# Performance work log

Measured on AMD Instinct MI355X. Metric: run time of the kernel, lower is better.

## Reference

```python
import math
import jax, jax.numpy as jnp
from jax import lax
import numpy as np

D_MODEL = 2048
BATCH = 2
SEQ = 4096
DEPTH = 1

GRID_W = 64
CTX_LEN = 256
N_ADA = 9
D_FF = 5632
SSM_WIDTH = 1024
SSM_GROUP = 16
SSM_GROUPS = SSM_WIDTH // SSM_GROUP
SSM_STATE = 64
RET_HEADS = 8
RET_DK = 128
RET_DV = 256
RET_QK_WIDTH = RET_HEADS * RET_DK
RET_V_WIDTH = RET_HEADS * RET_DV
RET_CHUNK = 128
ROPE_BASE = 10000.0
NORM_EPS = 1e-6
MIX_SPLITS = (SSM_WIDTH, RET_QK_WIDTH, RET_QK_WIDTH, RET_V_WIDTH, RET_V_WIDTH, D_MODEL, D_MODEL)
MIX_IN_WIDTH = sum(MIX_SPLITS)


def rmsnorm(h, g):
    hf = h.astype(jnp.float32)
    hf = hf * lax.rsqrt(jnp.mean(hf * hf, axis=-1, keepdims=True) + NORM_EPS)
    return (hf * g.astype(jnp.float32)).astype(h.dtype)


def head_rmsnorm(o):
    of = o.astype(jnp.float32)
    return of * lax.rsqrt(jnp.mean(of * of, axis=-1, keepdims=True) + NORM_EPS)


def ada_pre(h, ada, i, g):
    return rmsnorm(h, g) * (1.0 + ada[:, :, 3 * i + 1]) + ada[:, :, 3 * i]


def ada_post(h, out, ada, i, g, res_w):
    return (h + res_w * ada[:, :, 3 * i + 2] * rmsnorm(out, g)).astype(h.dtype)


def swiglu(h, w_in, w_out):
    gt, up = jnp.split(h @ w_in, 2, axis=-1)
    return (jax.nn.silu(gt) * up) @ w_out


def _flip(t, axis, rev):
    return jnp.flip(t, axis=axis) if rev else t


def rope_1d(t, pos):
    half = t.shape[-1] // 2
    inv = ROPE_BASE ** (-jnp.arange(half, dtype=jnp.float32) / half)
    ang = pos.astype(jnp.float32)[:, None] * inv
    cos = jnp.cos(ang).astype(t.dtype)
    sin = jnp.sin(ang).astype(t.dtype)
    t1, t2 = t[..., :half], t[..., half:]
    return jnp.concatenate([t1 * cos - t2 * sin, t1 * sin + t2 * cos], axis=-1)


def rope_2d(t, row, col):
    half = t.shape[-1] // 2
    return jnp.concatenate([rope_1d(t[..., :half], row), rope_1d(t[..., half:], col)], axis=-1)


def split_heads(t, dh):
    b, l, _ = t.shape
    return t.reshape(b, l, -1, dh).transpose(0, 2, 1, 3)


def merge_heads(o):
    b, h, l, dh = o.shape
    return o.transpose(0, 2, 1, 3).reshape(b, l, h * dh)


def complex_affine_combine(e1, e2):
    a1r, a1i, b1r, b1i = e1
    a2r, a2i, b2r, b2i = e2
    ar = a2r * a1r - a2i * a1i
    ai = a2r * a1i + a2i * a1r
    br = a2r * b1r - a2i * b1i + b2r
    bi = a2r * b1i + a2i * b1r + b2i
    return ar, ai, br, bi


def s5_scan(u, lam_re, lam_im, log_step, b_re, b_im, c_re, c_im, h0_re, h0_im, with_output):
    f32 = jnp.float32
    lam_re, lam_im = lam_re.astype(f32), lam_im.astype(f32)
    b_re, b_im = b_re.astype(f32), b_im.astype(f32)
    step = jnp.exp(log_step.astype(f32))[:, None]
    mag = jnp.exp(lam_re * step)
    a_re, a_im = mag * jnp.cos(lam_im * step), mag * jnp.sin(lam_im * step)
    den = lam_re * lam_re + lam_im * lam_im
    num_re, num_im = a_re - 1.0, a_im
    k_re = (num_re * lam_re + num_im * lam_im) / den
    k_im = (num_im * lam_re - num_re * lam_im) / den
    bb_re = k_re[..., None] * b_re - k_im[..., None] * b_im
    bb_im = k_re[..., None] * b_im + k_im[..., None] * b_re
    x_re = jnp.einsum('blgc,gpc->lbgp', u, bb_re)
    x_im = jnp.einsum('blgc,gpc->lbgp', u, bb_im)
    x_re = x_re.at[0].add(a_re * h0_re - a_im * h0_im)
    x_im = x_im.at[0].add(a_re * h0_im + a_im * h0_re)
    seq_len = u.shape[1]
    ar = jnp.broadcast_to(a_re, (seq_len, 1) + a_re.shape)
    ai = jnp.broadcast_to(a_im, (seq_len, 1) + a_im.shape)
    _, _, h_re, h_im = lax.associative_scan(complex_affine_combine, (ar, ai, x_re, x_im), axis=0)
    final = (h_re[-1], h_im[-1])
    if not with_output:
        return None, final
    y = (jnp.einsum('lbgp,gcp->blgc', h_re, c_re.astype(f32))
         - jnp.einsum('lbgp,gcp->blgc', h_im, c_im.astype(f32)))
    return y, final


def retention_chunked(q, k, v, log_gamma, s0, strict, with_output):
    b, h, seq_len, dk = k.shape
    dv = v.shape[-1]
    n = seq_len // RET_CHUNK
    kc = k.reshape(b, h, n, RET_CHUNK, dk)
    vc = v.reshape(b, h, n, RET_CHUNK, dv)
    pos = jnp.arange(RET_CHUNK, dtype=jnp.float32)
    lg = log_gamma[:, None]
    w_end = jnp.exp(lg * (RET_CHUNK - 1.0 - pos))
    kv = jnp.einsum('bhncd,bhnce->nbhde', kc * w_end[None, :, None, :, None], vc)
    g_chunk = jnp.exp(log_gamma * RET_CHUNK)[None, :, None, None]

    def step(s, inc):
        return g_chunk * s + inc, s

    s_final, s_in = lax.scan(step, s0, kv)
    if not with_output:
        return None, s_final
    qc = q.reshape(b, h, n, RET_CHUNK, dk)
    diff = pos[:, None] - pos[None, :]
    mask = diff > 0 if strict else diff >= 0
    decay = jnp.where(mask, jnp.exp(lg[:, :, None] * jnp.where(mask, diff, 0.0)), 0.0)
    scores = jnp.einsum('bhnid,bhnjd->bhnij', qc, kc) * decay[None, :, None]
    o = jnp.einsum('bhnij,bhnje->bhnie', scores, vc)
    w_in = jnp.exp(lg * (pos + 1.0))
    o = o + jnp.einsum('bhnid,nbhde->bhnie', qc * w_in[None, :, None, :, None], s_in)
    return o.reshape(b, h, seq_len, dv), s_final


def merge_branches(y_ssm, o_ret, g, gs, gr, ssm_glu_w, ret_w_proj, mix_w_out):
    a = jax.nn.gelu(y_ssm)
    ga, gb = jnp.split(a @ ssm_glu_w, 2, axis=-1)
    ssm_branch = ga * jax.nn.sigmoid(gb)
    ret_branch = (jax.nn.silu(g) * o_ret) @ ret_w_proj
    merged = jax.nn.sigmoid(gs) * ssm_branch + jax.nn.sigmoid(gr) * ret_branch
    return merged @ mix_w_out


def token_mixer(u_x, u_c, w_in, lam_re, lam_im, log_step, b_re, b_im, c_re, c_im, d_skip,
                glu_w, decay_logit, ret_w_proj, w_out, with_ctx_out):
    f32 = jnp.float32
    b, seq_len, _ = u_x.shape
    ctx_len = u_c.shape[1]
    dt = u_x.dtype
    rows = seq_len // GRID_W
    row = jnp.repeat(jnp.arange(rows, dtype=jnp.int32), GRID_W)
    col = jnp.tile(jnp.arange(GRID_W, dtype=jnp.int32), rows)
    cuts = [int(v) for v in np.cumsum(MIX_SPLITS)[:-1]]
    s_x, q_x, k_x, v_x, g_x, gs_x, gr_x = jnp.split(u_x @ w_in, cuts, axis=-1)
    s_c, q_c, k_c, v_c, g_c, gs_c, gr_c = jnp.split(u_c @ w_in, cuts, axis=-1)

    us_x = s_x.astype(f32).reshape(b, seq_len, SSM_GROUPS, SSM_GROUP)
    us_c = s_c.astype(f32).reshape(b, ctx_len, SSM_GROUPS, SSM_GROUP)
    dg = d_skip.astype(f32).reshape(SSM_GROUPS, SSM_GROUP)
    y_x = dg * us_x
    y_c = dg * us_c
    h_zero = jnp.zeros((b, SSM_GROUPS, SSM_STATE), f32)
    for d in range(2):
        rev = d == 1
        prm = (lam_re[d], lam_im[d], log_step[d], b_re[d], b_im[d], c_re[d], c_im[d])
        yc_d, (hc_re, hc_im) = s5_scan(_flip(us_c, 1, rev), *prm, h_zero, h_zero, with_ctx_out)
        yx_d, _ = s5_scan(_flip(us_x, 1, rev), *prm, hc_re, hc_im, True)
        y_x = y_x + _flip(yx_d, 1, rev)
        if with_ctx_out:
            y_c = y_c + _flip(yc_d, 1, rev)

    q_scale = RET_DK ** -0.5
    qx = rope_2d(split_heads(q_x, RET_DK), row, col) * q_scale
    kx = rope_2d(split_heads(k_x, RET_DK), row, col)
    vx = split_heads(v_x, RET_DV)
    qc = split_heads(q_c, RET_DK) * q_scale
    kc = split_heads(k_c, RET_DK)
    vc = split_heads(v_c, RET_DV)
    log_gamma = jax.nn.log_sigmoid(decay_logit.astype(f32))
    s_zero = jnp.zeros((b, RET_HEADS, RET_DK, RET_DV), f32)
    ox_dirs = []
    oc_dirs = []
    for d in range(2):
        rev = d == 1
        oc_d, s_ctx = retention_chunked(_flip(qc, 2, rev), _flip(kc, 2, rev), _flip(vc, 2, rev),
                                        log_gamma[d], s_zero, rev, with_ctx_out)
        ox_d, _ = retention_chunked(_flip(qx, 2, rev), _flip(kx, 2, rev), _flip(vx, 2, rev),
                                    log_gamma[d], s_ctx, rev, True)
        ox_dirs.append(_flip(ox_d, 2, rev))
        if with_ctx_out:
            oc_dirs.append(_flip(oc_d, 2, rev))
    o_x = merge_heads(head_rmsnorm(ox_dirs[0] + ox_dirs[1])).astype(dt)

    out_x = merge_branches(y_x.reshape(b, seq_len, SSM_WIDTH).astype(dt), o_x, g_x, gs_x, gr_x,
                           glu_w, ret_w_proj, w_out)
    if not with_ctx_out:
        return out_x, None
    o_c = merge_heads(head_rmsnorm(oc_dirs[0] + oc_dirs[1])).astype(dt)
    out_c = merge_branches(y_c.reshape(b, ctx_len, SSM_WIDTH).astype(dt), o_c, g_c, gs_c, gr_c,
                           glu_w, ret_w_proj, w_out)
    return out_x, out_c


def setup_inputs(seed: int = 0) -> dict:
    key = jax.random.key(seed)
    ks = jax.random.split(key, 24)
    f32 = jnp.float32
    G, P, H = SSM_GROUPS, SSM_STATE, RET_HEADS

    def normal(k, shape, scale):
        return jax.random.normal(k, shape, f32) * scale

    n_idx = jnp.arange(P, dtype=f32)
    heads = jnp.arange(H, dtype=f32)
    decay_base = jnp.log(2.0 ** (5.0 + heads) - 1.0)
    return {
        "x": normal(ks[0], (BATCH, SEQ, D_MODEL), 1.0),
        "c": normal(ks[1], (BATCH, D_MODEL), 1.0),
        "ctx": normal(ks[2], (BATCH, CTX_LEN, D_MODEL), 1.0),
        "c_ctx": normal(ks[3], (D_MODEL,), 1.0),
        "ada_w": normal(ks[4], (DEPTH, D_MODEL, N_ADA * D_MODEL), 0.5 * D_MODEL ** -0.5),
        "ada_b": normal(ks[5], (DEPTH, N_ADA * D_MODEL), 0.02),
        "norm_g": 1.0 + normal(ks[6], (DEPTH, 6, D_MODEL), 0.02),
        "ffn_w_in": normal(ks[7], (DEPTH, 2, D_MODEL, 2 * D_FF), D_MODEL ** -0.5),
        "ffn_w_out": normal(ks[8], (DEPTH, 2, D_FF, D_MODEL), D_FF ** -0.5),
        "mix_w_in": normal(ks[9], (DEPTH, D_MODEL, MIX_IN_WIDTH), D_MODEL ** -0.5),
        "ssm_lam_re": -0.5 + normal(ks[10], (DEPTH, 2, G, P), 0.01),
        "ssm_lam_im": math.pi * n_idx + normal(ks[11], (DEPTH, 2, G, P), 0.01),
        "ssm_log_step": jax.random.uniform(ks[12], (DEPTH, 2, G), f32, math.log(1e-3), math.log(1e-1)),
        "ssm_b_re": normal(ks[13], (DEPTH, 2, G, P, SSM_GROUP), (2 * SSM_GROUP) ** -0.5),
        "ssm_b_im": normal(ks[14], (DEPTH, 2, G, P, SSM_GROUP), (2 * SSM_GROUP) ** -0.5),
        "ssm_c_re": normal(ks[15], (DEPTH, 2, G, SSM_GROUP, P), P ** -0.5),
        "ssm_c_im": normal(ks[16], (DEPTH, 2, G, SSM_GROUP, P), P ** -0.5),
        "ssm_d": normal(ks[17], (DEPTH, SSM_WIDTH), 1.0),
        "ssm_glu_w": normal(ks[18], (DEPTH, SSM_WIDTH, 2 * D_MODEL), SSM_WIDTH ** -0.5),
        "ret_decay_logit": decay_base + normal(ks[19], (DEPTH, 2, H), 0.05),
        "ret_w_proj": normal(ks[20], (DEPTH, RET_V_WIDTH, D_MODEL), RET_V_WIDTH ** -0.5),
        "mix_w_out": normal(ks[21], (DEPTH, D_MODEL, D_MODEL), D_MODEL ** -0.5),
    }


def reference(x, c, ctx, c_ctx, ada_w, ada_b, norm_g, ffn_w_in, ffn_w_out, mix_w_in,
              ssm_lam_re, ssm_lam_im, ssm_log_step, ssm_b_re, ssm_b_im, ssm_c_re, ssm_c_im,
              ssm_d, ssm_glu_w, ret_decay_logit, ret_w_proj, mix_w_out):
# ... rest of the reference not shown
```

## Files before the change

### kernel.hip

```cpp
#include <hip/hip_runtime.h>
#include <cstdio>
#include <cstdint>

#define GAS __attribute__((address_space(1)))
#define LAS __attribute__((address_space(3)))
typedef unsigned short bf16;
typedef unsigned v4u __attribute__((ext_vector_type(4)));
typedef unsigned v2u __attribute__((ext_vector_type(2)));
typedef float f32x4 __attribute__((ext_vector_type(4)));
typedef float f32x2 __attribute__((ext_vector_type(2)));
typedef short bf16x8 __attribute__((ext_vector_type(8)));
typedef short bf16x4 __attribute__((ext_vector_type(4)));

constexpr int D = 2048, NB = 2, SEQ = 4096, MX = NB * SEQ, LC = 256, MC = NB * LC, MT = MX + MC;
constexpr int DFF = 5632, NFF = 2 * DFF, SW = 1024, NMIX = 11264, NH = 8, DK = 128, DV = 256, CH = 128, NCH = SEQ / CH;
constexpr int NADA = 9 * D;
constexpr float EPS = 1e-6f;
constexpr int NWAVES = 8;

constexpr size_t MiB = 1u << 20;
constexpr size_t WS_CTL = 0, CTL_ZERO_BYTES = 1 * MiB;
constexpr size_t WS_W1T = 1 * MiB, WS_W2T = 45 * MiB, WS_WMT = 67 * MiB, WS_WGT = 115 * MiB, WS_WPT = 123 * MiB, WS_WOT = 131 * MiB, WS_W3T = 139 * MiB, WS_W4T = 183 * MiB;
constexpr size_t WS_ABUF = 205 * MiB;
constexpr size_t WS_HBUF = 239 * MiB;
constexpr size_t WS_OBUF = 335 * MiB;
constexpr size_t WS_US = 403 * MiB;
constexpr size_t WS_Q = 420 * MiB, WS_QF = 436 * MiB, WS_QB = 452 * MiB;
constexpr size_t WS_K = 468 * MiB;
constexpr size_t WS_KFT = 484 * MiB, WS_KBT = 500 * MiB, WS_KFTC = 516 * MiB, WS_KBTC = 517 * MiB;
constexpr size_t WS_VT = 518 * MiB, WS_VTC = 550 * MiB;
constexpr size_t WS_YF = 552 * MiB;
constexpr size_t WS_S5WE = WS_YF, WS_S5WY1 = WS_YF + 8 * MiB, WS_S5WY2 = WS_YF + 16 * MiB, WS_S5KT = WS_YF + 24 * MiB, WS_S5BRF = WS_YF + 26 * MiB;
constexpr size_t WS_S5E = WS_ABUF, WS_S5ZH = WS_ABUF + 17 * MiB;
constexpr int S5_ROWS = 272;
constexpr size_t WS_AGLU = 584 * MiB;
constexpr size_t WS_TAB = 600 * MiB;
constexpr size_t WS_END = 602 * MiB;
constexpr size_t TAB_ROPE = 0, TAB_LG2 = 16384, TAB_AR = 32768, TAB_AI = 65536, TAB_END = 131072;
constexpr int CW_BAR = 4096;
constexpr size_t CTL_ADA = 65536;

#define RLX_AGENT __ATOMIC_RELAXED, __HIP_MEMORY_SCOPE_AGENT
#define LDS_WAIT() asm volatile("s_waitcnt lgkmcnt(0)" ::: "memory")
#define VM_WAIT() asm volatile("s_waitcnt vmcnt(0)" ::: "memory")

__device__ __forceinline__ unsigned f2bf(float f) { unsigned u = __builtin_bit_cast(unsigned, f); return (u + 0x7fffu + ((u >> 16) & 1u)) >> 16; }
__device__ __forceinline__ unsigned pk2(float lo, float hi) { return f2bf(lo) | (f2bf(hi) << 16); }
// ... 367 lines not shown
            const bool isctx = u.pm() >= 32;
            f32x4 cs0[8], cs1[8];
#pragma unroll
            for (int am = 0; am < 8; ++am) {
                const int row = u.pm() * 256 + (am >> 2) * 128 + wr * 64 + (am & 3) * 16 + fr;
                const int l = row & (SEQ - 1), pos = p ? (l & 63) : (l >> 6);
                if (!isctx) { cs0[am] = *(const f32x4*)(rope + pos * 32 + i0); cs1[am] = *(const f32x4*)(rope + pos * 32 + i0 + 2); }
                else { cs0[am] = (f32x4){1.f, 0.f, 1.f, 0.f}; cs1[am] = cs0[am]; }
            }
#pragma unroll
            for (int ai = 0; ai < 2; ++ai)
#pragma unroll
                for (int m = 0; m < 4; ++m) {
                    const int am = ai * 4 + m;
                    const int row = u.pm() * 256 + ai * 128 + wr * 64 + m * 16 + fr;
                    const int ic = row & (CH - 1);
                    const float cc[4] = {cs0[am][0], cs0[am][2], cs1[am][0], cs1[am][2]}, ss[4] = {cs0[am][1], cs0[am][3], cs1[am][1], cs1[am][3]};
#pragma unroll
                    for (int bj = 0; bj < 2; ++bj) {
                        const int head = 2 * u.pn() + bj;
                        float y1[4], y2[4];
#pragma unroll
                        for (int j = 0; j < 4; ++j) { const float x1 = acc[ai][bj][m][0][j], x2 = acc[ai][bj][m][1][j]; y1[j] = x1 * cc[j] - x2 * ss[j]; y2[j] = x1 * ss[j] + x2 * cc[j]; }
                        v2u a, b;
                        if (kind == MK_K) {
                            const float wf = __builtin_amdgcn_exp2f((float)(CH - 1 - ic) * lg2[head]), wb = __builtin_amdgcn_exp2f((float)ic * lg2[8 + head]);
                            bf16* kfp; bf16* kbp; size_t off;
                            if (!isctx) { off = (size_t)row * 1024 + head * 128 + d0; kfp = KFT; kbp = KBT;
                                a.x = cvt_pk_bf16(y1[0], y1[1]); a.y = cvt_pk_bf16(y1[2], y1[3]); b.x = cvt_pk_bf16(y2[0], y2[1]); b.y = cvt_pk_bf16(y2[2], y2[3]);
                                *(v2u*)(KN + off) = a; *(v2u*)(KN + off + 32) = b; }
                            else { off = (size_t)(row - MX) * 1024 + head * 128 + d0; kfp = KFTC; kbp = KBTC; }
                            a.x = cvt_pk_bf16(y1[0] * wf, y1[1] * wf); a.y = cvt_pk_bf16(y1[2] * wf, y1[3] * wf); b.x = cvt_pk_bf16(y2[0] * wf, y2[1] * wf); b.y = cvt_pk_bf16(y2[2] * wf, y2[3] * wf);
                            *(v2u*)(kfp + off) = a; *(v2u*)(kfp + off + 32) = b;
                            a.x = cvt_pk_bf16(y1[0] * wb, y1[1] * wb); a.y = cvt_pk_bf16(y1[2] * wb, y1[3] * wb); b.x = cvt_pk_bf16(y2[0] * wb, y2[1] * wb); b.y = cvt_pk_bf16(y2[2] * wb, y2[3] * wb);
                            *(v2u*)(kbp + off) = a; *(v2u*)(kbp + off + 32) = b;
                        } else {
                            const size_t off = (size_t)row * 1024 + head * 128 + d0;
                            const float qs = 0.08838834764831845f;
                            const float wf = qs * __builtin_amdgcn_exp2f((float)(ic + 1) * lg2[head]), wb = qs * __builtin_amdgcn_exp2f((float)(CH - ic) * lg2[8 + head]);
                            a.x = cvt_pk_bf16(y1[0] * qs, y1[1] * qs); a.y = cvt_pk_bf16(y1[2] * qs, y1[3] * qs); b.x = cvt_pk_bf16(y2[0] * qs, y2[1] * qs); b.y = cvt_pk_bf16(y2[2] * qs, y2[3] * qs);
                            *(v2u*)(Q + off) = a; *(v2u*)(Q + off + 32) = b;
                            a.x = cvt_pk_bf16(y1[0] * wf, y1[1] * wf); a.y = cvt_pk_bf16(y1[2] * wf, y1[3] * wf); b.x = cvt_pk_bf16(y2[0] * wf, y2[1] * wf); b.y = cvt_pk_bf16(y2[2] * wf, y2[3] * wf);
                            *(v2u*)(QF + off) = a; *(v2u*)(QF + off + 32) = b;
                            a.x = cvt_pk_bf16(y1[0] * wb, y1[1] * wb); a.y = cvt_pk_bf16(y1[2] * wb, y1[3] * wb); b.x = cvt_pk_bf16(y2[0] * wb, y2[1] * wb); b.y = cvt_pk_bf16(y2[2] * wb, y2[3] * wb);
                            *(v2u*)(QB + off) = a; *(v2u*)(QB + off + 32) = b;
                        }
                    }
                }
        } else if (kind == MK_VT) {
            const bool isctx = u.pn() >= 32;
#pragma unroll
            for (int ai = 0; ai < 2; ++ai)
#pragma unroll
                for (int m = 0; m < 4; ++m) {
                    const int f = u.pm() * 256 + ai * 128 + wr * 64 + m * 16 + fr;
#pragma unroll
                    for (int bj = 0; bj < 2; ++bj) {
                        const f32x4 a = acc[ai][bj][m][0], b = acc[ai][bj][m][1];
                        v4u w; w.x = cvt_pk_bf16(a[0], a[1]); w.y = cvt_pk_bf16(a[2], a[3]); w.z = cvt_pk_bf16(b[0], b[1]); w.w = cvt_pk_bf16(b[2], b[3]);
                        const int tc = bj * 128 + wc * 32 + 8 * fq;
// ... 40 lines not shown
    float* out; unsigned char* ws;
};
typedef const Args __attribute__((address_space(4)))* KArgsPtr;
__device__ __forceinline__ KArgsPtr kargs() { KArgsPtr p = (KArgsPtr)__builtin_amdgcn_kernarg_segment_ptr(); asm volatile("" : "+s"(p)); return p; }
#define FIN(k) ((const float*)kargs()->in[k])

__device__ __forceinline__ int map_pair(int n, int half) { const int h = n < half ? n : n - half, up = n >= half; return 256 * (h >> 7) + 128 * up + (h & 127); }
__device__ __forceinline__ int map_mix(int n) {
    if (n < 1024 || n >= 3072) return n;
    const int base = n & ~127, d = n & 127, p = d >> 6, e = d & 63, s = e >> 5, i = e & 31, t = 32 * p + i;
    return base + 32 * (t >> 4) + 8 * ((t >> 2) & 3) + 4 * s + (t & 3);
}
template <int MAPID>
__device__ __forceinline__ void transpose_item(const float* W, int ldw, int K, int nblk, bf16* WT, int row_off, int half, LAS float* scr, int item, int lane) {
    const int kb = item / nblk, nb = item % nblk, k0 = 64 * kb, n0 = 32 * nb;
#pragma unroll 8
    for (int i = 0; i < 32; ++i) { const int kk = 2 * i + (lane >> 5); scr[kk * 33 + (lane & 31)] = W[(size_t)(k0 + kk) * ldw + n0 + (lane & 31)]; }
    LDS_WAIT(); asm volatile("" ::: "memory");
    const int c = lane & 7;
#pragma unroll
    for (int j = 0; j < 4; ++j) { const int n = (lane >> 3) + 8 * j; const LAS float* s = scr + (8 * c) * 33 + n;
        v4u o; o.x = pk2(s[0 * 33], s[1 * 33]); o.y = pk2(s[2 * 33], s[3 * 33]); o.z = pk2(s[4 * 33], s[5 * 33]); o.w = pk2(s[6 * 33], s[7 * 33]);
        const int nn = n0 + n; const int dr = MAPID == 0 ? nn : (MAPID == 1 ? map_pair(nn, half) : map_mix(nn));
        *(v4u*)(WT + (size_t)(row_off + dr) * K + k0 + 8 * c) = o; }
    LDS_WAIT(); asm volatile("" ::: "memory");
}
__device__ __forceinline__ void sincos_d(double x, double& s, double& c) {
    const double TWO_PI = 6.283185307179586476925286766559;
    x -= TWO_PI * __builtin_rint(x / TWO_PI);
    const double h = 0.125 * x, h2 = h * h;
    double sn = h * (1.0 + h2 * (-1.0 / 6 + h2 * (1.0 / 120 + h2 * (-1.0 / 5040 + h2 * (1.0 / 362880 + h2 * (-1.0 / 39916800 + h2 * (1.0 / 6227020800.0)))))));
    double cs = 1.0 + h2 * (-0.5 + h2 * (1.0 / 24 + h2 * (-1.0 / 720 + h2 * (1.0 / 40320 + h2 * (-1.0 / 3628800 + h2 * (1.0 / 479001600.0 + h2 * (-1.0 / 87178291200.0)))))));
// ... 26 lines not shown
            const double inv = exp_d(-(double)i * (9.210340371976182736 / 32.0));
            double s, c; sincos_d((double)pos * inv, s, c);
            ((f32x2*)(tab + TAB_ROPE))[idx] = (f32x2){(float)c, (float)s};
        }
        for (int idx = gt; idx < 16; idx += NT) {
            const double x = (double)FIN(19)[idx];
            ((float*)(tab + TAB_LG2))[idx] = (float)(-log1p_small_d(exp_d(-x)) * 1.4426950408889634074);
        }
        for (int idx = gt; idx < 2 * 64 * 64; idx += NT) {
            const int dg = idx >> 6, p = idx & 63;
            const double lr = (double)FIN(10)[idx], li = (double)FIN(11)[idx], step = exp_d((double)FIN(12)[dg]);
            const double mag = exp_d(lr * step); double sn, cs; sincos_d(li * step, sn, cs);
            const double ar = mag * cs, ai = mag * sn, den = lr * lr + li * li, nr = ar - 1.0, ni = ai;
            const double kr = (nr * lr + ni * li) / den, ki = (ni * lr - nr * li) / den;
            ((float*)(tab + TAB_AR))[idx] = (float)ar; ((float*)(tab + TAB_AI))[idx] = (float)ai;
            float* brf = (float*)(ws + WS_S5BRF) + (size_t)idx * 32;
            const float* bre = FIN(13) + (size_t)idx * 16; const float* bim = FIN(14) + (size_t)idx * 16;
            for (int c = 0; c < 16; ++c) { const double br = (double)bre[c], bi = (double)bim[c];
                brf[2 * c] = (float)(kr * br - ki * bi); brf[2 * c + 1] = (float)(kr * bi + ki * br); }
        }
    }
    if (do_ada) {
        float* ADA = (float*)(ws + WS_CTL + CTL_ADA);
        const float* aw = FIN(4);
        for (int it = gw; it < 16 * 72; it += NGW) {
            const int kc = it / 72, cb = it % 72, k0 = kc * 128, col = cb * 256 + 4 * lane_;
            for (int i = lane_; i < 384; i += 64) { const int v = i >> 7, k = i & 127; const float x = v == 0 ? FIN(1)[k0 + k] : (v == 1 ? FIN(1)[D + k0 + k] : FIN(3)[k0 + k]); scr[i] = x / (1.0f + __expf(-x)); }
            LDS_WAIT(); asm volatile("" ::: "memory");
            f32x4 a0 = {0.f, 0.f, 0.f, 0.f}, a1 = a0, a2 = a0;
#pragma unroll 8
// ... 74 lines not shown
                v2u w; w.x = cvt_pk_bf16(v[0], v[1]); w.y = cvt_pk_bf16(v[2], v[3]);
                *(v2u*)(A + (size_t)r * D + c) = w; }
        }
    }
}

__device__ __forceinline__ void cpow_f(float ar, float ai, int k, float& pr, float& pi) {
    float rr = 1.f, ri = 0.f, br = ar, bi = ai;
#pragma unroll
    for (int bit = 0; bit < 5; ++bit) { if (k & (1 << bit)) { const float t = rr * br - ri * bi; ri = rr * bi + ri * br; rr = t; } const float t2 = br * br - bi * bi; bi = 2.f * br * bi; br = t2; }
    pr = rr; pi = ri;
}
__device__ __forceinline__ void s5_tables1(Frame& F, const Args& args) {
    int lane_ = lane_id(); asm volatile("" : "+v"(lane_));
    const int gt = (F.vcu * NWAVES + F.wave) * 64 + lane_, NT = F.G * NWAVES * 64;
    const float* AR = (const float*)(F.ws + WS_TAB + TAB_AR); const float* AI = (const float*)(F.ws + WS_TAB + TAB_AI);
    const float* BRF = (const float*)(F.ws + WS_S5BRF);
    const float* cre = FIN(15); const float* cim = FIN(16);
    float* KT = (float*)(F.ws + WS_S5KT); bf16* WE = (bf16*)(F.ws + WS_S5WE); bf16* WY2 = (bf16*)(F.ws + WS_S5WY2);
    for (int idx = gt; idx < 64 * 2 * 16 * 16; idx += NT) {
        const int c = idx & 15, k = (idx >> 4) & 15, dir = (idx >> 8) & 1, g = idx >> 9, dg = dir * 64 + g;
        float acc[16];
#pragma unroll
        for (int j = 0; j < 16; ++j) acc[j] = 0.f;
        for (int p = 0; p < 64; ++p) {
            float pr, pi; cpow_f(AR[dg * 64 + p], AI[dg * 64 + p], k, pr, pi);
            const float Cr = cre[(dg * 16 + c) * 64 + p], Ci = cim[(dg * 16 + c) * 64 + p], Gr = Cr * pr - Ci * pi, Gi = Cr * pi + Ci * pr;
            const f32x4* b4 = (const f32x4*)(BRF + (size_t)(dg * 64 + p) * 32);
#pragma unroll
            for (int j = 0; j < 8; ++j) { const f32x4 v = b4[j]; acc[2 * j] += Gr * v[0] - Gi * v[1]; acc[2 * j + 1] += Gr * v[2] - Gi * v[3]; }
        }
        float* o = KT + ((size_t)((g * 2 + dir) * 16 + k) * 16 + c) * 16;
#pragma unroll
        for (int j = 0; j < 4; ++j) *(f32x4*)(o + 4 * j) = (f32x4){acc[4 * j], acc[4 * j + 1], acc[4 * j + 2], acc[4 * j + 3]};
    }
    for (int idx = gt; idx < 64 * 256 * 16; idx += NT) {
        const int s = idx & 15, r = (idx >> 4) & 255, g = idx >> 12, dir = r >> 7, part = (r >> 6) & 1, p = r & 63, dg = dir * 64 + g;
        float pr, pi; cpow_f(AR[dg * 64 + p], AI[dg * 64 + p], dir ? s : 15 - s, pr, pi);
        const f32x4* b4 = (const f32x4*)(BRF + (size_t)(dg * 64 + p) * 32);
        float v[16];
#pragma unroll
        for (int j = 0; j < 8; ++j) { const f32x4 q = b4[j]; v[2 * j] = part ? (pr * q[1] + pi * q[0]) : (pr * q[0] - pi * q[1]); v[2 * j + 1] = part ? (pr * q[3] + pi * q[2]) : (pr * q[2] - pi * q[3]); }
        bf16* o = WE + ((size_t)(g * 256 + r)) * 256 + s * 16;
        v4u w0, w1; w0.x = pk2(v[0], v[1]); w0.y = pk2(v[2], v[3]); w0.z = pk2(v[4], v[5]); w0.w = pk2(v[6], v[7]); w1.x = pk2(v[8], v[9]); w1.y = pk2(v[10], v[11]); w1.z = pk2(v[12], v[13]); w1.w = pk2(v[14], v[15]);
        *(v4u*)o = w0; *(v4u*)(o + 8) = w1;
    }
    for (int idx = gt; idx < 64 * 256 * 32; idx += NT) {
        const int cb = idx & 31, row = (idx >> 5) & 255, g = idx >> 13, t = row >> 4, c = row & 15, col0 = 8 * cb, dir = col0 >> 7, part = (col0 >> 6) & 1, p0 = col0 & 63, dg = dir * 64 + g;
        float v[8];
#pragma unroll
        for (int j = 0; j < 8; ++j) { const int p = p0 + j; float pr, pi; cpow_f(AR[dg * 64 + p], AI[dg * 64 + p], dir ? 16 - t : t + 1, pr, pi);
            const float Cr = cre[(dg * 16 + c) * 64 + p], Ci = cim[(dg * 16 + c) * 64 + p]; v[j] = part ? -(Cr * pi + Ci * pr) : (Cr * pr - Ci * pi); }
        v4u w; w.x = pk2(v[0], v[1]); w.y = pk2(v[2], v[3]); w.z = pk2(v[4], v[5]); w.w = pk2(v[6], v[7]);
        *(v4u*)(WY2 + ((size_t)(g * 256 + row)) * 256 + col0) = w;
    }
}
__device__ __forceinline__ void s5_tables2(Frame& F, const Args& args) {
    int lane_ = lane_id(); asm volatile("" : "+v"(lane_));
    const int gt = (F.vcu * NWAVES + F.wave) * 64 + lane_, NT = F.G * NWAVES * 64;
    const float* KT = (const float*)(F.ws + WS_S5KT); bf16* WY1 = (bf16*)(F.ws + WS_S5WY1); const float* dskip = FIN(17);
    for (int idx = gt; idx < 64 * 256 * 16; idx += NT) {
        const int s = idx & 15, row = (idx >> 4) & 255, g = idx >> 12, t = row >> 4, c = row & 15;
        float v[16];
#pragma unroll
        for (int j = 0; j < 16; ++j) v[j] = 0.f;
        if (s <= t) { const f32x4* k4 = (const f32x4*)(KT + ((size_t)((g * 2 + 0) * 16 + (t - s)) * 16 + c) * 16);
#pragma unroll
// ... 82 lines not shown
        for (int k = 0; k < S5_ROWS; ++k) {
            const int row = dir ? (S5_ROWS - 1 - k) : (k < 16 ? 256 + k : k - 16);
            const float er = bflo((unsigned)EL[row * 128 + p]), ei = bflo((unsigned)EL[row * 128 + 64 + p]);
            EL[row * 128 + p] = (bf16)f2bf(hr); EL[row * 128 + 64 + p] = (bf16)f2bf(hi);
            const float nr = ar * hr - ai * hi + er, ni = ar * hi + ai * hr + ei; hr = nr; hi = ni;
        }
    }
    __syncthreads();
    for (int i = tid; i < 256 * 16; i += NWAVES * 64) { const int row = i >> 4, ck = i & 15; *(v4u*)(ZH + ((size_t)(bg * 256 + row)) * 256 + dir * 128 + ck * 8) = *(const LAS v4u*)(EL + row * 128 + ck * 8); }
    __syncthreads();
}

constexpr int RS_PITCH = 136;
constexpr int RS_BUF = (128 + 32) * RS_PITCH * 2;
__device__ __forceinline__ void phase_rstate(Frame& F) {
    const bf16* KFT = (const bf16*)(F.ws + WS_KFT); const bf16* KBT = (const bf16*)(F.ws + WS_KBT);
    const bf16* KFTC = (const bf16*)(F.ws + WS_KFTC); const bf16* KBTC = (const bf16*)(F.ws + WS_KBTC);
    const bf16* VT = (const bf16*)(F.ws + WS_VT); const bf16* VTC = (const bf16*)(F.ws + WS_VTC);
    bf16* SIN = (bf16*)(F.ws + WS_OBUF);
    const float* lg2 = (const float*)(F.ws + WS_TAB + TAB_LG2);
    const int lane0 = lane_id();
    const int w = F.wave;
    for (int unit = F.vcu; unit < NB * NH * 2 * 8; unit += F.G) {
        int lane = lane0; asm volatile("" : "+v"(lane));
        const int tid = w * 64 + lane, fr = lane & 15, fq = lane >> 4;
        const int sl = unit & 7, dir = (unit >> 3) & 1, h = (unit >> 4) & 7, b = unit >> 7;
        const float gC = __builtin_amdgcn_exp2f((float)CH * lg2[dir * 8 + h]);
        const int bh = b * NH + h;
        const bf16* kT = dir ? KBT : KFT; const bf16* kTc = dir ? KBTC : KFTC;
        const int prow = tid >> 4, pc = tid & 15;
        f32x4 st[2] = {{0.f, 0.f, 0.f, 0.f}, {0.f, 0.f, 0.f, 0.f}};
#define RS_ISSUE(k, R) do { if ((k) < 34) { const bf16* kb_; const bf16* vb_; int ls_; \
            if ((k) < 2) { const int cc_ = dir ? (1 - (k)) : (k); ls_ = LC; kb_ = kTc + (size_t)(b * LC + cc_ * CH) * 1024 + h * DK; vb_ = VTC + (size_t)(bh * DV + 32 * sl) * LC + cc_ * CH; } \
            else { const int n_ = dir ? (33 - (k)) : ((k) - 2); ls_ = SEQ; kb_ = kT + (size_t)(b * SEQ + n_ * CH) * 1024 + h * DK; vb_ = VT + (size_t)(bh * DV + 32 * sl) * SEQ + n_ * CH; } \
            _Pragma("unroll") for (int i_ = 0; i_ < 4; ++i_) R[i_] = *(const v4u*)(kb_ + (size_t)(prow + 32 * i_) * 1024 + pc * 8);     \
            R[4] = *(const v4u*)(vb_ + (size_t)prow * ls_ + pc * 8); } } while (0)
#define RS_STEP(k, R) do { LAS bf16* buf_ = (LAS bf16*)(F.lds + ((k) & 1) * RS_BUF); \
            _Pragma("unroll") for (int i_ = 0; i_ < 4; ++i_) *(LAS v4u*)(buf_ + (prow + 32 * i_) * RS_PITCH + pc * 8) = R[i_]; \
            *(LAS v4u*)(buf_ + (128 + prow) * RS_PITCH + pc * 8) = R[4]; } while (0)
#define RS_COMP(k) do { const LAS bf16* buf_ = (const LAS bf16*)(F.lds + ((k) & 1) * RS_BUF); \
            const int n_ = (k) < 2 ? -1 : (dir ? (33 - (k)) : ((k) - 2)); \
            if (n_ >= 0) { _Pragma("unroll") for (int et = 0; et < 2; ++et) { v2u o; o.x = cvt_pk_bf16(st[et][0], st[et][1]); o.y = cvt_pk_bf16(st[et][2], st[et][3]); \
                *(v2u*)(SIN + ((((size_t)(bh * 2 + dir) * NCH + n_) * DV + 32 * sl + 16 * et + fr) * DK + 16 * w + 4 * fq)) = o; } } \
            bf16x8 kf_[4];                         \
            { const unsigned ta_ = (unsigned)(size_t)buf_ + (unsigned)((8 * fq + (fr >> 2)) * (RS_PITCH * 2) + (16 * w + 4 * (fr & 3)) * 2); v2u t0_, t1_, t2_, t3_, t4_, t5_, t6_, t7_; \
              asm volatile("ds_read_b64_tr_b16 %0, %8\n\tds_read_b64_tr_b16 %1, %8 offset:1088\n\tds_read_b64_tr_b16 %2, %8 offset:8704\n\tds_read_b64_tr_b16 %3, %8 offset:9792\n\t" \
                           "ds_read_b64_tr_b16 %4, %8 offset:17408\n\tds_read_b64_tr_b16 %5, %8 offset:18496\n\tds_read_b64_tr_b16 %6, %8 offset:26112\n\tds_read_b64_tr_b16 %7, %8 offset:27200\n\ts_waitcnt lgkmcnt(0)" \
                           : "=&v"(t0_), "=&v"(t1_), "=&v"(t2_), "=&v"(t3_), "=&v"(t4_), "=&v"(t5_), "=&v"(t6_), "=&v"(t7_) : "v"(ta_) : "memory"); \
              kf_[0] = __builtin_bit_cast(bf16x8, (v4u){t0_.x, t0_.y, t1_.x, t1_.y}); kf_[1] = __builtin_bit_cast(bf16x8, (v4u){t2_.x, t2_.y, t3_.x, t3_.y}); \
              kf_[2] = __builtin_bit_cast(bf16x8, (v4u){t4_.x, t4_.y, t5_.x, t5_.y}); kf_[3] = __builtin_bit_cast(bf16x8, (v4u){t6_.x, t6_.y, t7_.x, t7_.y}); } \
            _Pragma("unroll") for (int et = 0; et < 2; ++et) { f32x4 kv = {0.f, 0.f, 0.f, 0.f}; \
                _Pragma("unroll") for (int ks = 0; ks < 4; ++ks) { const bf16x8 vf_ = *(const LAS bf16x8*)(buf_ + (128 + 16 * et + fr) * RS_PITCH + 32 * ks + 8 * fq); kv = __builtin_amdgcn_mfma_f32_16x16x32_bf16(kf_[ks], vf_, kv, 0, 0, 0); } \
                st[et] = st[et] * gC + kv; } } while (0)
// ... 5 lines not shown
            RS_ISSUE(k + 3, RA);
            if (k + 1 < 34) { RS_STEP(k + 1, RB); __syncthreads(); RS_COMP(k + 1); }
            RS_ISSUE(k + 4, RB);
            if (k + 2 < 34) { RS_STEP(k + 2, RC); __syncthreads(); RS_COMP(k + 2); }
        }
        __syncthreads();
#undef RS_ISSUE
#undef RS_STEP
#undef RS_COMP
    }
}

constexpr int RO_PITCH = 136;
constexpr int RO_SLOT = 256 * RO_PITCH * 2;
__device__ __forceinline__ void phase_rout(Frame& F) {
    const bf16* Q = (const bf16*)(F.ws + WS_Q); const bf16* QF = (const bf16*)(F.ws + WS_QF); const bf16* QB = (const bf16*)(F.ws + WS_QB);
    const bf16* KN = (const bf16*)(F.ws + WS_K); const bf16* VT = (const bf16*)(F.ws + WS_VT);
    const bf16* SIN = (const bf16*)(F.ws + WS_OBUF);
    bf16* SG = (bf16*)(F.ws + WS_HBUF);
    const float* lg2 = (const float*)(F.ws + WS_TAB + TAB_LG2);
    LAS bf16* SA = (LAS bf16*)F.lds; LAS bf16* SB = (LAS bf16*)(F.lds + RO_SLOT);
    const int lane0 = lane_id();
    const int w = F.wave;
    for (int unit = F.vcu; unit < NB * NH * NCH; unit += F.G) {
        int lane = lane0; asm volatile("" : "+v"(lane));
        const int tid = w * 64 + lane, fr = lane & 15, fq = lane >> 4;
        const int n = unit & 31, h = (unit >> 5) & 7, b = unit >> 8, bh = b * NH + h;
        const float lgf = lg2[h], lgb = lg2[8 + h];
        const int tok0 = b * SEQ + n * CH;
        const int i = 16 * w + fr;
        const size_t qoff = (size_t)(tok0 + i) * 1024 + h * DK;
// ... 35 lines not shown
                const v2u lo = *(const LAS v2u*)vp, hi2 = *(const LAS v2u*)(vp + 16);
                v4u vw; vw.x = lo.x; vw.y = lo.y; vw.z = hi2.x; vw.w = hi2.y;
                o[et] = __builtin_amdgcn_mfma_f32_16x16x32_bf16(__builtin_bit_cast(bf16x8, vw), pf, o[et], 0, 0, 0);
            }
        }
        __syncthreads();
        {
            const bf16* sf = SIN + (((size_t)(bh * 2 + 0) * NCH + n) * DV) * DK; const bf16* sb = SIN + (((size_t)(bh * 2 + 1) * NCH + n) * DV) * DK;
            v4u fr_[8], br_[8];
#pragma unroll
            for (int it = 0; it < 8; ++it) { const int q = tid + 512 * it; fr_[it] = *(const v4u*)(sf + (size_t)q * 8); br_[it] = *(const v4u*)(sb + (size_t)q * 8); }
#pragma unroll
            for (int it = 0; it < 8; ++it) { const int q = tid + 512 * it, e = q >> 4, pc = q & 15; *(LAS v4u*)(SA + e * RO_PITCH + pc * 8) = fr_[it]; *(LAS v4u*)(SB + e * RO_PITCH + pc * 8) = br_[it]; }
        }
        bf16x8 qff[4], qbf[4];
#pragma unroll
        for (int ks = 0; ks < 4; ++ks) { qff[ks] = *(const bf16x8*)(QF + qoff + 32 * ks + 8 * fq); qbf[ks] = *(const bf16x8*)(QB + qoff + 32 * ks + 8 * fq); }
        __syncthreads();
#pragma unroll
        for (int ks = 0; ks < 4; ++ks)
#pragma unroll
            for (int et = 0; et < 16; ++et) {
                const bf16x8 s1 = *(const LAS bf16x8*)(SA + (16 * et + fr) * RO_PITCH + 32 * ks + 8 * fq), s2 = *(const LAS bf16x8*)(SB + (16 * et + fr) * RO_PITCH + 32 * ks + 8 * fq);
                o[et] = __builtin_amdgcn_mfma_f32_16x16x32_bf16(s1, qff[ks], o[et], 0, 0, 0);
                o[et] = __builtin_amdgcn_mfma_f32_16x16x32_bf16(s2, qbf[ks], o[et], 0, 0, 0);
            }
        float ss = 0.f;
#pragma unroll
        for (int et = 0; et < 16; ++et) ss += (o[et][0] * o[et][0] + o[et][1] * o[et][1]) + (o[et][2] * o[et][2] + o[et][3] * o[et][3]);
        ss += shfl_xor_l(ss, 16, lane); ss += shfl_xor_l(ss, 32, lane);
        const float rinv = 1.0f / sqrtf(ss * (1.0f / DV) + EPS);
        bf16* gp = SG + (size_t)(tok0 + i) * D + h * DV + 4 * fq;
// ... 229 lines not shown
```

Measured before the change: 2.030 ms.

## Apply retention decay weights on the fly instead of storing decayed Q/K copies

```diff
diff --git a/kernel.hip b/kernel.hip
--- a/kernel.hip
+++ b/kernel.hip
@@ -30,7 +30,7 @@
 constexpr size_t WS_KFT = 484 * MiB, WS_KBT = 500 * MiB, WS_KFTC = 516 * MiB, WS_KBTC = 517 * MiB;
 constexpr size_t WS_VT = 518 * MiB, WS_VTC = 550 * MiB;
 constexpr size_t WS_YF = 552 * MiB;
-constexpr size_t WS_S5WE = WS_YF, WS_S5WY1 = WS_YF + 8 * MiB, WS_S5WY2 = WS_YF + 16 * MiB, WS_S5KT = WS_YF + 24 * MiB, WS_S5BRF = WS_YF + 26 * MiB;
+constexpr size_t WS_S5WE = WS_YF, WS_S5WY1 = WS_YF + 8 * MiB, WS_S5WY2 = WS_YF + 16 * MiB, WS_S5KT = WS_YF + 24 * MiB, WS_S5BRF = WS_YF + 26 * MiB, WS_S5APOW = WS_YF + 28 * MiB;
 constexpr size_t WS_S5E = WS_ABUF, WS_S5ZH = WS_ABUF + 17 * MiB;
 constexpr int S5_ROWS = 272;
 constexpr size_t WS_AGLU = 584 * MiB;
@@ -428,7 +428,6 @@
                 for (int m = 0; m < 4; ++m) {
                     const int am = ai * 4 + m;
                     const int row = u.pm() * 256 + ai * 128 + wr * 64 + m * 16 + fr;
-                    const int ic = row & (CH - 1);
                     const float cc[4] = {cs0[am][0], cs0[am][2], cs1[am][0], cs1[am][2]}, ss[4] = {cs0[am][1], cs0[am][3], cs1[am][1], cs1[am][3]};
 #pragma unroll
                     for (int bj = 0; bj < 2; ++bj) {
@@ -436,28 +435,16 @@
                         float y1[4], y2[4];
 #pragma unroll
                         for (int j = 0; j < 4; ++j) { const float x1 = acc[ai][bj][m][0][j], x2 = acc[ai][bj][m][1][j]; y1[j] = x1 * cc[j] - x2 * ss[j]; y2[j] = x1 * ss[j] + x2 * cc[j]; }
-                        v2u a, b;
+                        const int cpos = 32 * wc + 8 * fq;
+                        v4u w;
                         if (kind == MK_K) {
-                            const float wf = __builtin_amdgcn_exp2f((float)(CH - 1 - ic) * lg2[head]), wb = __builtin_amdgcn_exp2f((float)ic * lg2[8 + head]);
-                            bf16* kfp; bf16* kbp; size_t off;
-                            if (!isctx) { off = (size_t)row * 1024 + head * 128 + d0; kfp = KFT; kbp = KBT;
-                                a.x = cvt_pk_bf16(y1[0], y1[1]); a.y = cvt_pk_bf16(y1[2], y1[3]); b.x = cvt_pk_bf16(y2[0], y2[1]); b.y = cvt_pk_bf16(y2[2], y2[3]);
-                                *(v2u*)(KN + off) = a; *(v2u*)(KN + off + 32) = b; }
-                            else { off = (size_t)(row - MX) * 1024 + head * 128 + d0; kfp = KFTC; kbp = KBTC; }
-                            a.x = cvt_pk_bf16(y1[0] * wf, y1[1] * wf); a.y = cvt_pk_bf16(y1[2] * wf, y1[3] * wf); b.x = cvt_pk_bf16(y2[0] * wf, y2[1] * wf); b.y = cvt_pk_bf16(y2[2] * wf, y2[3] * wf);
-                            *(v2u*)(kfp + off) = a; *(v2u*)(kfp + off + 32) = b;
-                            a.x = cvt_pk_bf16(y1[0] * wb, y1[1] * wb); a.y = cvt_pk_bf16(y1[2] * wb, y1[3] * wb); b.x = cvt_pk_bf16(y2[0] * wb, y2[1] * wb); b.y = cvt_pk_bf16(y2[2] * wb, y2[3] * wb);
-                            *(v2u*)(kbp + off) = a; *(v2u*)(kbp + off + 32) = b;
+                            w.x = cvt_pk_bf16(y1[0], y1[1]); w.y = cvt_pk_bf16(y1[2], y1[3]); w.z = cvt_pk_bf16(y2[0], y2[1]); w.w = cvt_pk_bf16(y2[2], y2[3]);
+                            if (!isctx) *(v4u*)(KN + (size_t)row * 1024 + head * 128 + cpos) = w;
+                            else *(v4u*)(KFTC + (size_t)(row - MX) * 1024 + head * 128 + cpos) = w;
                         } else {
-                            const size_t off = (size_t)row * 1024 + head * 128 + d0;
                             const float qs = 0.08838834764831845f;
-                            const float wf = qs * __builtin_amdgcn_exp2f((float)(ic + 1) * lg2[head]), wb = qs * __builtin_amdgcn_exp2f((float)(CH - ic) * lg2[8 + head]);
-                            a.x = cvt_pk_bf16(y1[0] * qs, y1[1] * qs); a.y = cvt_pk_bf16(y1[2] * qs, y1[3] * qs); b.x = cvt_pk_bf16(y2[0] * qs, y2[1] * qs); b.y = cvt_pk_bf16(y2[2] * qs, y2[3] * qs);
-                            *(v2u*)(Q + off) = a; *(v2u*)(Q + off + 32) = b;
-                            a.x = cvt_pk_bf16(y1[0] * wf, y1[1] * wf); a.y = cvt_pk_bf16(y1[2] * wf, y1[3] * wf); b.x = cvt_pk_bf16(y2[0] * wf, y2[1] * wf); b.y = cvt_pk_bf16(y2[2] * wf, y2[3] * wf);
-                            *(v2u*)(QF + off) = a; *(v2u*)(QF + off + 32) = b;
-                            a.x = cvt_pk_bf16(y1[0] * wb, y1[1] * wb); a.y = cvt_pk_bf16(y1[2] * wb, y1[3] * wb); b.x = cvt_pk_bf16(y2[0] * wb, y2[1] * wb); b.y = cvt_pk_bf16(y2[2] * wb, y2[3] * wb);
-                            *(v2u*)(QB + off) = a; *(v2u*)(QB + off + 32) = b;
+                            w.x = cvt_pk_bf16(y1[0] * qs, y1[1] * qs); w.y = cvt_pk_bf16(y1[2] * qs, y1[3] * qs); w.z = cvt_pk_bf16(y2[0] * qs, y2[1] * qs); w.w = cvt_pk_bf16(y2[2] * qs, y2[3] * qs);
+                            *(v4u*)(Q + (size_t)row * 1024 + head * 128 + cpos) = w;
                         }
                     }
                 }
@@ -528,8 +515,11 @@
 template <int MAPID>
 __device__ __forceinline__ void transpose_item(const float* W, int ldw, int K, int nblk, bf16* WT, int row_off, int half, LAS float* scr, int item, int lane) {
     const int kb = item / nblk, nb = item % nblk, k0 = 64 * kb, n0 = 32 * nb;
-#pragma unroll 8
-    for (int i = 0; i < 32; ++i) { const int kk = 2 * i + (lane >> 5); scr[kk * 33 + (lane & 31)] = W[(size_t)(k0 + kk) * ldw + n0 + (lane & 31)]; }
+    float wv[32];
+#pragma unroll
+    for (int i = 0; i < 32; ++i) wv[i] = W[(size_t)(k0 + 2 * i + (lane >> 5)) * ldw + n0 + (lane & 31)];
+#pragma unroll
+    for (int i = 0; i < 32; ++i) scr[(2 * i + (lane >> 5)) * 33 + (lane & 31)] = wv[i];
     LDS_WAIT(); asm volatile("" ::: "memory");
     const int c = lane & 7;
 #pragma unroll
@@ -586,6 +576,8 @@
             const double ar = mag * cs, ai = mag * sn, den = lr * lr + li * li, nr = ar - 1.0, ni = ai;
             const double kr = (nr * lr + ni * li) / den, ki = (ni * lr - nr * li) / den;
             ((float*)(tab + TAB_AR))[idx] = (float)ar; ((float*)(tab + TAB_AI))[idx] = (float)ai;
+            { f32x2* apw = (f32x2*)(ws + WS_S5APOW) + (size_t)dg * 17 * 64 + p; double pr = 1.0, pi = 0.0;
+              for (int k = 0; k < 17; ++k) { apw[k * 64] = (f32x2){(float)pr, (float)pi}; const double t = pr * ar - pi * ai; pi = pr * ai + pi * ar; pr = t; } }
             float* brf = (float*)(ws + WS_S5BRF) + (size_t)idx * 32;
             const float* bre = FIN(13) + (size_t)idx * 16; const float* bim = FIN(14) + (size_t)idx * 16;
             for (int c = 0; c < 16; ++c) { const double br = (double)bre[c], bi = (double)bim[c];
@@ -690,29 +682,26 @@
 __device__ __forceinline__ void s5_tables1(Frame& F, const Args& args) {
     int lane_ = lane_id(); asm volatile("" : "+v"(lane_));
     const int gt = (F.vcu * NWAVES + F.wave) * 64 + lane_, NT = F.G * NWAVES * 64;
-    const float* AR = (const float*)(F.ws + WS_TAB + TAB_AR); const float* AI = (const float*)(F.ws + WS_TAB + TAB_AI);
+    const f32x2* APW = (const f32x2*)(F.ws + WS_S5APOW);
     const float* BRF = (const float*)(F.ws + WS_S5BRF);
     const float* cre = FIN(15); const float* cim = FIN(16);
     float* KT = (float*)(F.ws + WS_S5KT); bf16* WE = (bf16*)(F.ws + WS_S5WE); bf16* WY2 = (bf16*)(F.ws + WS_S5WY2);
-    for (int idx = gt; idx < 64 * 2 * 16 * 16; idx += NT) {
-        const int c = idx & 15, k = (idx >> 4) & 15, dir = (idx >> 8) & 1, g = idx >> 9, dg = dir * 64 + g;
-        float acc[16];
-#pragma unroll
-        for (int j = 0; j < 16; ++j) acc[j] = 0.f;
+    for (int idx = gt; idx < 64 * 2 * 16 * 16 * 4; idx += NT) {
+        const int c4 = idx & 3, c = (idx >> 2) & 15, k = (idx >> 6) & 15, dir = (idx >> 10) & 1, g = idx >> 11, dg = dir * 64 + g;
+        const f32x2* ap = APW + (size_t)(dg * 17 + k) * 64; const float* cr = cre + (dg * 16 + c) * 64; const float* ci = cim + (dg * 16 + c) * 64;
+        const float* br = BRF + (size_t)dg * 64 * 32 + c4 * 8;
+        f32x4 acc = {0.f, 0.f, 0.f, 0.f};
+#pragma unroll 8
         for (int p = 0; p < 64; ++p) {
-            float pr, pi; cpow_f(AR[dg * 64 + p], AI[dg * 64 + p], k, pr, pi);
-            const float Cr = cre[(dg * 16 + c) * 64 + p], Ci = cim[(dg * 16 + c) * 64 + p], Gr = Cr * pr - Ci * pi, Gi = Cr * pi + Ci * pr;
-            const f32x4* b4 = (const f32x4*)(BRF + (size_t)(dg * 64 + p) * 32);
-#pragma unroll
-            for (int j = 0; j < 8; ++j) { const f32x4 v = b4[j]; acc[2 * j] += Gr * v[0] - Gi * v[1]; acc[2 * j + 1] += Gr * v[2] - Gi * v[3]; }
-        }
-        float* o = KT + ((size_t)((g * 2 + dir) * 16 + k) * 16 + c) * 16;
-#pragma unroll
-        for (int j = 0; j < 4; ++j) *(f32x4*)(o + 4 * j) = (f32x4){acc[4 * j], acc[4 * j + 1], acc[4 * j + 2], acc[4 * j + 3]};
+            const f32x2 a = ap[p]; const float Cr = cr[p], Ci = ci[p], Gr = Cr * a[0] - Ci * a[1], Gi = Cr * a[1] + Ci * a[0];
+            const f32x4 b0 = *(const f32x4*)(br + p * 32), b1 = *(const f32x4*)(br + p * 32 + 4);
+            acc[0] += Gr * b0[0] - Gi * b0[1]; acc[1] += Gr * b0[2] - Gi * b0[3]; acc[2] += Gr * b1[0] - Gi * b1[1]; acc[3] += Gr * b1[2] - Gi * b1[3];
+        }
+        *(f32x4*)(KT + ((size_t)((g * 2 + dir) * 16 + k) * 16 + c) * 16 + c4 * 4) = acc;
     }
     for (int idx = gt; idx < 64 * 256 * 16; idx += NT) {
         const int s = idx & 15, r = (idx >> 4) & 255, g = idx >> 12, dir = r >> 7, part = (r >> 6) & 1, p = r & 63, dg = dir * 64 + g;
-        float pr, pi; cpow_f(AR[dg * 64 + p], AI[dg * 64 + p], dir ? s : 15 - s, pr, pi);
+        const f32x2 a = APW[(size_t)(dg * 17 + (dir ? s : 15 - s)) * 64 + p]; const float pr = a[0], pi = a[1];
         const f32x4* b4 = (const f32x4*)(BRF + (size_t)(dg * 64 + p) * 32);
         float v[16];
 #pragma unroll
@@ -723,10 +712,10 @@
     }
     for (int idx = gt; idx < 64 * 256 * 32; idx += NT) {
         const int cb = idx & 31, row = (idx >> 5) & 255, g = idx >> 13, t = row >> 4, c = row & 15, col0 = 8 * cb, dir = col0 >> 7, part = (col0 >> 6) & 1, p0 = col0 & 63, dg = dir * 64 + g;
+        const f32x2* ap = APW + (size_t)(dg * 17 + (dir ? 16 - t : t + 1)) * 64 + p0; const float* cr = cre + (dg * 16 + c) * 64 + p0; const float* ci = cim + (dg * 16 + c) * 64 + p0;
         float v[8];
 #pragma unroll
-        for (int j = 0; j < 8; ++j) { const int p = p0 + j; float pr, pi; cpow_f(AR[dg * 64 + p], AI[dg * 64 + p], dir ? 16 - t : t + 1, pr, pi);
-            const float Cr = cre[(dg * 16 + c) * 64 + p], Ci = cim[(dg * 16 + c) * 64 + p]; v[j] = part ? -(Cr * pi + Ci * pr) : (Cr * pr - Ci * pi); }
+        for (int j = 0; j < 8; ++j) { const f32x2 a = ap[j]; const float Cr = cr[j], Ci = ci[j]; v[j] = part ? -(Cr * a[1] + Ci * a[0]) : (Cr * a[0] - Ci * a[1]); }
         v4u w; w.x = pk2(v[0], v[1]); w.y = pk2(v[2], v[3]); w.z = pk2(v[4], v[5]); w.w = pk2(v[6], v[7]);
         *(v4u*)(WY2 + ((size_t)(g * 256 + row)) * 256 + col0) = w;
     }
@@ -839,8 +828,7 @@
 constexpr int RS_PITCH = 136;
 constexpr int RS_BUF = (128 + 32) * RS_PITCH * 2;
 __device__ __forceinline__ void phase_rstate(Frame& F) {
-    const bf16* KFT = (const bf16*)(F.ws + WS_KFT); const bf16* KBT = (const bf16*)(F.ws + WS_KBT);
-    const bf16* KFTC = (const bf16*)(F.ws + WS_KFTC); const bf16* KBTC = (const bf16*)(F.ws + WS_KBTC);
+    const bf16* KNL = (const bf16*)(F.ws + WS_K); const bf16* KNC = (const bf16*)(F.ws + WS_KFTC);
     const bf16* VT = (const bf16*)(F.ws + WS_VT); const bf16* VTC = (const bf16*)(F.ws + WS_VTC);
     bf16* SIN = (bf16*)(F.ws + WS_OBUF);
     const float* lg2 = (const float*)(F.ws + WS_TAB + TAB_LG2);
@@ -852,8 +840,11 @@
         const int sl = unit & 7, dir = (unit >> 3) & 1, h = (unit >> 4) & 7, b = unit >> 7;
         const float gC = __builtin_amdgcn_exp2f((float)CH * lg2[dir * 8 + h]);
         const int bh = b * NH + h;
-        const bf16* kT = dir ? KBT : KFT; const bf16* kTc = dir ? KBTC : KFTC;
+        const bf16* kT = KNL; const bf16* kTc = KNC;
         const int prow = tid >> 4, pc = tid & 15;
+        float kw[4];
+#pragma unroll
+        for (int i_ = 0; i_ < 4; ++i_) { const int j = prow + 32 * i_; kw[i_] = __builtin_amdgcn_exp2f((float)(dir ? j : CH - 1 - j) * lg2[dir * 8 + h]); }
         f32x4 st[2] = {{0.f, 0.f, 0.f, 0.f}, {0.f, 0.f, 0.f, 0.f}};
 #define RS_ISSUE(k, R) do { if ((k) < 34) { const bf16* kb_; const bf16* vb_; int ls_; \
             if ((k) < 2) { const int cc_ = dir ? (1 - (k)) : (k); ls_ = LC; kb_ = kTc + (size_t)(b * LC + cc_ * CH) * 1024 + h * DK; vb_ = VTC + (size_t)(bh * DV + 32 * sl) * LC + cc_ * CH; } \
@@ -861,7 +852,9 @@
             _Pragma("unroll") for (int i_ = 0; i_ < 4; ++i_) R[i_] = *(const v4u*)(kb_ + (size_t)(prow + 32 * i_) * 1024 + pc * 8);     \
             R[4] = *(const v4u*)(vb_ + (size_t)prow * ls_ + pc * 8); } } while (0)
 #define RS_STEP(k, R) do { LAS bf16* buf_ = (LAS bf16*)(F.lds + ((k) & 1) * RS_BUF); \
-            _Pragma("unroll") for (int i_ = 0; i_ < 4; ++i_) *(LAS v4u*)(buf_ + (prow + 32 * i_) * RS_PITCH + pc * 8) = R[i_]; \
+            _Pragma("unroll") for (int i_ = 0; i_ < 4; ++i_) { const v4u r_ = R[i_]; const float w_ = kw[i_]; v4u s_; \
+                s_.x = cvt_pk_bf16(bflo(r_.x) * w_, bfhi(r_.x) * w_); s_.y = cvt_pk_bf16(bflo(r_.y) * w_, bfhi(r_.y) * w_); s_.z = cvt_pk_bf16(bflo(r_.z) * w_, bfhi(r_.z) * w_); s_.w = cvt_pk_bf16(bflo(r_.w) * w_, bfhi(r_.w) * w_); \
+                *(LAS v4u*)(buf_ + (prow + 32 * i_) * RS_PITCH + pc * 8) = s_; } \
             *(LAS v4u*)(buf_ + (128 + prow) * RS_PITCH + pc * 8) = R[4]; } while (0)
 #define RS_COMP(k) do { const LAS bf16* buf_ = (const LAS bf16*)(F.lds + ((k) & 1) * RS_BUF); \
             const int n_ = (k) < 2 ? -1 : (dir ? (33 - (k)) : ((k) - 2)); \
@@ -897,7 +890,7 @@
 constexpr int RO_PITCH = 136;
 constexpr int RO_SLOT = 256 * RO_PITCH * 2;
 __device__ __forceinline__ void phase_rout(Frame& F) {
-    const bf16* Q = (const bf16*)(F.ws + WS_Q); const bf16* QF = (const bf16*)(F.ws + WS_QF); const bf16* QB = (const bf16*)(F.ws + WS_QB);
+    const bf16* Q = (const bf16*)(F.ws + WS_Q);
     const bf16* KN = (const bf16*)(F.ws + WS_K); const bf16* VT = (const bf16*)(F.ws + WS_VT);
     const bf16* SIN = (const bf16*)(F.ws + WS_OBUF);
     bf16* SG = (bf16*)(F.ws + WS_HBUF);
@@ -963,8 +956,12 @@
             for (int it = 0; it < 8; ++it) { const int q = tid + 512 * it, e = q >> 4, pc = q & 15; *(LAS v4u*)(SA + e * RO_PITCH + pc * 8) = fr_[it]; *(LAS v4u*)(SB + e * RO_PITCH + pc * 8) = br_[it]; }
         }
         bf16x8 qff[4], qbf[4];
-#pragma unroll
-        for (int ks = 0; ks < 4; ++ks) { qff[ks] = *(const bf16x8*)(QF + qoff + 32 * ks + 8 * fq); qbf[ks] = *(const bf16x8*)(QB + qoff + 32 * ks + 8 * fq); }
+        { const float wfq = __builtin_amdgcn_exp2f((float)(i + 1) * lgf), wbq = __builtin_amdgcn_exp2f((float)(CH - i) * lgb);
+#pragma unroll
+          for (int ks = 0; ks < 4; ++ks) { const v4u qw = __builtin_bit_cast(v4u, qf[ks]); v4u a, b2;
+            a.x = cvt_pk_bf16(bflo(qw.x) * wfq, bfhi(qw.x) * wfq); a.y = cvt_pk_bf16(bflo(qw.y) * wfq, bfhi(qw.y) * wfq); a.z = cvt_pk_bf16(bflo(qw.z) * wfq, bfhi(qw.z) * wfq); a.w = cvt_pk_bf16(bflo(qw.w) * wfq, bfhi(qw.w) * wfq);
+            b2.x = cvt_pk_bf16(bflo(qw.x) * wbq, bfhi(qw.x) * wbq); b2.y = cvt_pk_bf16(bflo(qw.y) * wbq, bfhi(qw.y) * wbq); b2.z = cvt_pk_bf16(bflo(qw.z) * wbq, bfhi(qw.z) * wbq); b2.w = cvt_pk_bf16(bflo(qw.w) * wbq, bfhi(qw.w) * wbq);
+            qff[ks] = __builtin_bit_cast(bf16x8, a); qbf[ks] = __builtin_bit_cast(bf16x8, b2); } }
         __syncthreads();
 #pragma unroll
         for (int ks = 0; ks < 4; ++ks)
```

Result: faster. 1.940 ms (-4.4%).
